# Performance work log

Measured on AMD Instinct MI355X. Metric: run time of the kernel, lower is better.

Reference implementation:

```python
"""Two-layer hybrid diffusion backbone over latent tokens with an un-noised context prefix.

Each layer is a single sandwich-normalised, adaLN-modulated mixer sub-layer whose mixing
width is split into two parallel head groups that read the same normalised input:
  group A: bidirectional Griffin RG-LRU (width-4 directional short conv + gated linear recurrence),
  group B: Conformer convolution module (GLU -> axial depthwise conv width 31 -> LayerNorm -> swish).
Each group is multiplied by its own SiLU gate path (Mamba-style widening); the groups are
concatenated and passed through one output projection.

Inputs:  x (BATCH, SEQ, D_MODEL), c (BATCH, D_MODEL), ctx (BATCH, CTX_LEN, D_MODEL), c_ctx (D_MODEL,)
         plus per-layer parameters stacked on a leading DEPTH axis.
Output:  latent stream (BATCH, SEQ, D_MODEL).
"""
import jax, jax.numpy as jnp
from jax import lax

D_MODEL = 1024
BATCH = 2
SEQ = 8192
DEPTH = 2

GRID_W = 64
CTX_LEN = 256
N_DIR = 2
LRU_WIDTH = 512
LRU_HEADS = 8
LRU_HEAD_DIM = LRU_WIDTH // LRU_HEADS
LRU_CONV = 4
LRU_C = 8.0
CONV_WIDTH = 512
CONV_K = 31
CONV_PAD = CONV_K // 2
MIX_WIDTH = LRU_WIDTH + CONV_WIDTH
IN_WIDTH = 2 * LRU_WIDTH + 3 * CONV_WIDTH
EPS = 1e-6


def rms_norm(x, g):
    xf = x.astype(jnp.float32)
    y = xf * lax.rsqrt(jnp.mean(xf * xf, axis=-1, keepdims=True) + EPS)
    return (y * g.astype(jnp.float32)).astype(x.dtype)


def layer_norm(x, g, b):
    xf = x.astype(jnp.float32)
    xc = xf - jnp.mean(xf, axis=-1, keepdims=True)
    var = jnp.mean(xc * xc, axis=-1, keepdims=True)
    return (xc * lax.rsqrt(var + EPS) * g.astype(jnp.float32) + b.astype(jnp.float32)).astype(x.dtype)


def depthwise_conv1d(u, taps, pad):
    return lax.conv_general_dilated(
        u, taps[:, None, :].astype(u.dtype), window_strides=(1,), padding=[pad],
        dimension_numbers=('NWC', 'WIO', 'NWC'), feature_group_count=u.shape[-1])


def rglru_coeffs(v, w_r, b_r, w_i, b_i, lam):
    bn, t, _ = v.shape
    vh = v.reshape(bn, t, LRU_HEADS, LRU_HEAD_DIM)
    r = jax.nn.sigmoid((jnp.einsum('bthi,hij->bthj', vh, w_r).reshape(bn, t, LRU_WIDTH) + b_r).astype(jnp.float32))
    i = jax.nn.sigmoid((jnp.einsum('bthi,hij->bthj', vh, w_i).reshape(bn, t, LRU_WIDTH) + b_i).astype(jnp.float32))
    log_a = -LRU_C * r * jax.nn.softplus(-lam.astype(jnp.float32))
    a = jnp.exp(log_a)
    b = jnp.sqrt(-jnp.expm1(2.0 * log_a)) * (i * v.astype(jnp.float32))
    return a, b


def linear_scan(a, b, h0, reverse):
    if reverse:
        a = jnp.flip(a, axis=1)
        b = jnp.flip(b, axis=1)

    def combine(left, right):
        return (left[0] * right[0], right[0] * left[1] + right[1])

    a_cum, h = lax.associative_scan(combine, (a, b), axis=1)
    h = h + a_cum * h0[:, None, :]
    h_last = h[:, -1]
    if reverse:
        h = jnp.flip(h, axis=1)
    return h, h_last


def rglru_branch(vc_in, vx_in, conv_w, conv_b, w_r, b_r, w_i, b_i, lam):
    out_c = jnp.zeros(vc_in.shape, jnp.float32)
    out_x = jnp.zeros(vx_in.shape, jnp.float32)
    for d in range(N_DIR):
        pad = (LRU_CONV - 1, 0) if d == 0 else (0, LRU_CONV - 1)
        vc = depthwise_conv1d(vc_in, conv_w[d], pad) + conv_b[d]
        ac, bc = rglru_coeffs(vc, w_r[d], b_r[d], w_i[d], b_i[d], lam[d])
        h0 = jnp.zeros((vc.shape[0], LRU_WIDTH), jnp.float32)
        hc, hc_last = linear_scan(ac, bc, h0, reverse=(d == 1))
        vx = depthwise_conv1d(vx_in, conv_w[d], pad) + conv_b[d]
        ax, bx = rglru_coeffs(vx, w_r[d], b_r[d], w_i[d], b_i[d], lam[d])
        hx, _ = linear_scan(ax, bx, hc_last, reverse=(d == 1))
        out_c = out_c + hc
        out_x = out_x + hx
    return out_c, out_x


def conformer_latent(val, glu, dw_w, dw_b, ln_g, ln_b, rows):
    v = val * jax.nn.sigmoid(glu)
    bn = v.shape[0]
    half = CONV_WIDTH // 2
    grid = v.reshape(bn, rows, GRID_W, CONV_WIDTH)
    taps_h = dw_w[:, :half][None, :, None, :].astype(v.dtype)
    taps_v = dw_w[:, half:][:, None, None, :].astype(v.dtype)
    yh = lax.conv_general_dilated(grid[..., :half], taps_h, (1, 1), [(0, 0), (CONV_PAD, CONV_PAD)],
                                  dimension_numbers=('NHWC', 'HWIO', 'NHWC'), feature_group_count=half)
    yv = lax.conv_general_dilated(grid[..., half:], taps_v, (1, 1), [(CONV_PAD, CONV_PAD), (0, 0)],
                                  dimension_numbers=('NHWC', 'HWIO', 'NHWC'), feature_group_count=half)
    y = jnp.concatenate([yh, yv], axis=-1).reshape(bn, rows * GRID_W, CONV_WIDTH) + dw_b
    return jax.nn.silu(layer_norm(y, ln_g, ln_b))


def conformer_context(val, glu, dw_w, dw_b, ln_g, ln_b):
    v = val * jax.nn.sigmoid(glu)
    y = depthwise_conv1d(v, dw_w, (CONV_PAD, CONV_PAD)) + dw_b
    return jax.nn.silu(layer_norm(y, ln_g, ln_b))


def hybrid_layer(x, xc, c_act, cctx_act, w_mod, b_mod, g_pre, g_post, w_in, conv_a_w, conv_a_b,
                 w_rgate, b_rgate, w_igate, b_igate, lru_lambda, dw_w, dw_b, ln_g, ln_b, w_out,
                 rows, update_ctx):
    mod_x = (c_act @ w_mod + b_mod)[:, None, :]
    mod_c = (cctx_act @ w_mod + b_mod)[None, None, :]
    shift_x, scale_x, gate_x = jnp.split(mod_x, 3, axis=-1)
    shift_c, scale_c, gate_c = jnp.split(mod_c, 3, axis=-1)

    hx = rms_norm(x, g_pre) * (1.0 + scale_x) + shift_x
    hc = rms_norm(xc, g_pre) * (1.0 + scale_c) + shift_c

    splits = [LRU_WIDTH, 2 * LRU_WIDTH, 2 * LRU_WIDTH + CONV_WIDTH, 2 * LRU_WIDTH + 2 * CONV_WIDTH]
    ux = hx @ w_in
    a_val_x, a_gate_x, b_val_x, b_glu_x, b_gate_x = jnp.split(ux, splits, axis=-1)
    if update_ctx:
        uc = hc @ w_in
        a_val_c, a_gate_c, b_val_c, b_glu_c, b_gate_c = jnp.split(uc, splits, axis=-1)
    else:
        a_val_c = hc @ w_in[:, :LRU_WIDTH]

    rec_c, rec_x = rglru_branch(a_val_c, a_val_x, conv_a_w, conv_a_b, w_rgate, b_rgate,
                                w_igate, b_igate, lru_lambda)
    conv_x = conformer_latent(b_val_x, b_glu_x, dw_w, dw_b, ln_g, ln_b, rows)

    mix_x = jnp.concatenate([rec_x.astype(x.dtype) * jax.nn.silu(a_gate_x),
                             conv_x * jax.nn.silu(b_gate_x)], axis=-1) @ w_out
    x = x + gate_x * rms_norm(mix_x, g_post)

    if update_ctx:
        conv_c = conformer_context(b_val_c, b_glu_c, dw_w, dw_b, ln_g, ln_b)
        mix_c = jnp.concatenate([rec_c.astype(xc.dtype) * jax.nn.silu(a_gate_c),
                                 conv_c * jax.nn.silu(b_gate_c)], axis=-1) @ w_out
        xc = xc + gate_c * rms_norm(mix_c, g_post)
    return x, xc


def setup_inputs(seed: int = 0) -> dict:
    key = jax.random.key(seed)
    ks = jax.random.split(key, 24)
    D = D_MODEL
    f32 = jnp.float32
    nrm = lambda k, shape, s: jax.random.normal(k, shape, f32) * s
    x = nrm(ks[0], (BATCH, SEQ, D), 1.0)
    c = nrm(ks[1], (BATCH, D), 1.0)
    ctx = nrm(ks[2], (BATCH, CTX_LEN, D), 1.0)
    c_ctx = nrm(ks[3], (D,), 1.0)
    w_mod = nrm(ks[4], (DEPTH, D, 3 * D), 0.5 * D ** -0.5)
    b_mod = nrm(ks[5], (DEPTH, 3 * D), 0.02)
    g_pre = 1.0 + nrm(ks[6], (DEPTH, D), 0.02)
    g_post = 1.0 + nrm(ks[7], (DEPTH, D), 0.02)
    w_in = nrm(ks[8], (DEPTH, D, IN_WIDTH), D ** -0.5)
    conv_a_w = nrm(ks[9], (DEPTH, N_DIR, LRU_CONV, LRU_WIDTH), LRU_CONV ** -0.5)
    conv_a_b = nrm(ks[10], (DEPTH, N_DIR, LRU_WIDTH), 0.02)
    w_rgate = nrm(ks[11], (DEPTH, N_DIR, LRU_HEADS, LRU_HEAD_DIM, LRU_HEAD_DIM), LRU_HEAD_DIM ** -0.5)
    b_rgate = nrm(ks[12], (DEPTH, N_DIR, LRU_WIDTH), 0.02)
    w_igate = nrm(ks[13], (DEPTH, N_DIR, LRU_HEADS, LRU_HEAD_DIM, LRU_HEAD_DIM), LRU_HEAD_DIM ** -0.5)
    b_igate = nrm(ks[14], (DEPTH, N_DIR, LRU_WIDTH), 0.02)
    u = jax.random.uniform(ks[15], (DEPTH, N_DIR, LRU_WIDTH), f32, 0.9, 0.999)
    a0 = u ** (1.0 / LRU_C)
    lru_lambda = jnp.log(a0) - jnp.log1p(-a0)
    dw_w = nrm(ks[16], (DEPTH, CONV_K, CONV_WIDTH), CONV_K ** -0.5)
    dw_b = nrm(ks[17], (DEPTH, CONV_WIDTH), 0.02)
    ln_g = 1.0 + nrm(ks[18], (DEPTH, CONV_WIDTH), 0.02)
    ln_b = nrm(ks[19], (DEPTH, CONV_WIDTH), 0.02)
    w_out = nrm(ks[20], (DEPTH, MIX_WIDTH, D), MIX_WIDTH ** -0.5)
    return {"x": x, "c": c, "ctx": ctx, "c_ctx": c_ctx, "w_mod": w_mod, "b_mod": b_mod,
            "g_pre": g_pre, "g_post": g_post, "w_in": w_in, "conv_a_w": conv_a_w,
            "conv_a_b": conv_a_b, "w_rgate": w_rgate, "b_rgate": b_rgate, "w_igate": w_igate,
            "b_igate": b_igate, "lru_lambda": lru_lambda, "dw_w": dw_w, "dw_b": dw_b,
            "ln_g": ln_g, "ln_b": ln_b, "w_out": w_out}


def reference(x, c, ctx, c_ctx, w_mod, b_mod, g_pre, g_post, w_in, conv_a_w, conv_a_b,
              w_rgate, b_rgate, w_igate, b_igate, lru_lambda, dw_w, dw_b, ln_g, ln_b, w_out):
    rows = x.shape[1] // GRID_W
    c_act = jax.nn.silu(c)
    cctx_act = jax.nn.silu(c_ctx)
    xc = ctx
    for l in range(DEPTH):
        x, xc = hybrid_layer(x, xc, c_act, cctx_act, w_mod[l], b_mod[l], g_pre[l], g_post[l], w_in[l],
                             conv_a_w[l], conv_a_b[l], w_rgate[l], b_rgate[l], w_igate[l], b_igate[l],
                             lru_lambda[l], dw_w[l], dw_b[l], ln_g[l], ln_b[l], w_out[l],
                             rows, update_ctx=(l < DEPTH - 1))
    return x
```

## Files before the change

kernel.hip:

```cpp
#include <hip/hip_runtime.h>
#include <hip/hip_cooperative_groups.h>
#include <cstdio>
#include <cstdint>
namespace cg = cooperative_groups;
#define MK_PER_PHASE 0
namespace pg8 {
#define PG8_LAS __attribute__((address_space(3)))
typedef unsigned short bf16_t;
typedef short bf16x8 __attribute__((ext_vector_type(8)));
typedef float f32x4 __attribute__((ext_vector_type(4)));
typedef unsigned u32x4 __attribute__((ext_vector_type(4)));
constexpr int BM = 256, BK = 64, HALF = 128, HTB = HALF * BK * 2  , STAGE_BYTES = 8 * HTB, NXCD = 8, WGM = 8;

__host__ __device__ __forceinline__ int lds_byte(int r, int c) { const int st = (r >> 4) * 2 + (c >> 5), rr = r & 15, cc = c & 31, ob = rr * 64 + cc * 2; return st * 1024 + (ob ^ (((ob >> 9) & 1) << 5)); }
__host__ __device__ __forceinline__ void stage_rc(int b, int& R, int& C) { const int st = b / 1024, sb = b % 1024, swz = sb ^ (((sb >> 9) & 1) << 5); R = (st >> 1) * 16 + swz / 64; C = (st & 1) * 32 + (swz % 64) / 2; }
__host__ __device__ __forceinline__ int perm32(int rho) { const int n = rho >> 4, i = rho & 15; return 8 * (i >> 2) + 4 * n + (i & 3); }

struct Unit { int pm, pn; };
struct Gemm { const bf16_t* A; const bf16_t* Bt; int M, N, K; };

struct StaticOrder {
    int nM, nN, nwg, G, c;
    __host__ __device__ void init(int M, int N, int G_, int c_) { nM = M / BM; nN = N / BM; nwg = nM * nN; G = G_; c = c_; }
    __host__ __device__ bool next(int i, Unit& u) const {
// ... 269 lines not shown
            *(LAS f32x4*)(part + (0 * 64 + ks) * 32 + cq * 4) = acc0;
            *(LAS f32x4*)(part + (1 * 64 + ks) * 32 + cq * 4) = acc1;
            *(LAS f32x4*)(part + (2 * 64 + ks) * 32 + cq * 4) = acc2;
            __syncthreads();
            if (tid < 96) { const int v = tid >> 5, col = tid & 31; float s = a.in[I_BMOD][l * 3072 + n0 + col];
                for (int k2 = 0; k2 < 64; ++k2) s += part[(v * 64 + k2) * 32 + col];
                MOD[(l * 3 + v) * 3072 + n0 + col] = s; }
            __syncthreads();
        }
    }
    { float* SP8 = (float*)(ws + WS_SP8); for (int idx = bx * NTHR + tid; idx < 2048; idx += G * NTHR) SP8[idx] = -8.0f * log1pf(__expf(-a.in[I_LAM][idx])); }
    {
        v4u* GWF = (v4u*)(ws + WS_GWF);
        for (int idx = bx * NTHR + tid; idx < 32768; idx += G * NTHR) {
            const int ln = idx & 63, kk = (idx >> 6) & 1, ct = (idx >> 7) & 3, h = (idx >> 9) & 7, g = (idx >> 12) & 1, d = (idx >> 13) & 1, l = idx >> 14;
            const float* W = (g == 0 ? a.in[I_WR] : a.in[I_WI]) + (size_t)(((l * 2 + d) * 8 + h) * 64) * 64;
            const int k0 = 32 * kk + 8 * (ln >> 4), col = 16 * ct + (ln & 15);
            float e[8];
#pragma unroll
            for (int j = 0; j < 8; ++j) e[j] = W[(k0 + j) * 64 + col];
            v4u o; o.x = pk2(e[0], e[1]); o.y = pk2(e[2], e[3]); o.z = pk2(e[4], e[5]); o.w = pk2(e[6], e[7]);
            GWF[idx] = o;
        }
    }
    {
        LAS float* scr = (LAS float*)(lds + wave * 16384);
        const int gw = bx * NWAVES + wave, NGW = G * NWAVES;
        constexpr int I_1 = (1024 / 64) * (NIN / 32), I_2 = (1024 / 64) * (1024 / 32), NITEMS = 2 * (I_1 + I_2);
        bf16* BT1 = (bf16*)(ws + WS_BT1); bf16* BT2 = (bf16*)(ws + WS_BT2);
        for (int it = gw; it < NITEMS; it += NGW) {
            int r = it;
            if (r < I_1) { p0_transpose_item(a.in[I_WIN], 1024, NIN, BT1, scr, r, lane, true); continue; } r -= I_1;
            if (r < I_1) { p0_transpose_item(a.in[I_WIN] + (size_t)1024 * NIN, 1024, NIN, BT1 + (size_t)NIN * 1024, scr, r, lane, true); continue; } r -= I_1;
            if (r < I_2) { p0_transpose_item(a.in[I_WOUT], 1024, 1024, BT2, scr, r, lane, false); continue; } r -= I_2;
            p0_transpose_item(a.in[I_WOUT] + (size_t)1024 * 1024, 1024, 1024, BT2 + (size_t)1024 * 1024, scr, r, lane, false);
        }
    }
}

__device__ __forceinline__ void norm_phase(const Args& a, int mode, int lane, int wave) {
    unsigned char* ws = a.ws;
    const float* MOD = (const float*)(ws + WS_MOD); const bf16* MIX = (const bf16*)(ws + WS_MIX); const float* SSQ = (const float*)(ws + WS_SSQ);
    float* XC1 = (float*)(ws + WS_XC1); bf16* H = (bf16*)(ws + WS_H);
    const int gw = blockIdx.x * NWAVES + wave, NGW = gridDim.x * NWAVES;
    const int nrows = (mode == 2) ? MLAT : MROWS, lu = (mode == 1) ? 0 : 1, ln = (mode == 0) ? 0 : 1;
    for (int row = gw; row < nrows; row += NGW) {
        const int vsel = row < MLAT ? (row >> 13) : 2;
        const float* src;
        if (mode == 2) src = a.out + (size_t)row * 1024;
        else src = row < MLAT ? a.in[I_X] + (size_t)row * 1024 : a.in[I_CTX] + (size_t)(row - MLAT) * 1024;
        f32x4 v[4];
#pragma unroll
        for (int j = 0; j < 4; ++j) v[j] = *((const f32x4*)src + lane + 64 * j);
        if (mode >= 1) {
            const float sp = lane < 16 ? SSQ[(size_t)row * 16 + lane] : 0.f;
            const float rstd = rsqrtf(wave_sum(sp) * (1.0f / 1024.0f) + EPSF);
            const float* gate = MOD + (lu * 3 + vsel) * 3072 + 2048; const float* gp = a.in[I_GPOST] + lu * 1024;
#pragma unroll
            for (int j = 0; j < 4; ++j) { const v2u mq = *((const v2u*)(MIX + (size_t)row * 1024) + lane + 64 * j); const f32x4 mx = {bflo(mq.x), bfhi(mq.x), bflo(mq.y), bfhi(mq.y)};
                const f32x4 gt = *((const f32x4*)gate + lane + 64 * j), gv = *((const f32x4*)gp + lane + 64 * j);
                v[j] += gt * (mx * rstd * gv); }
            float* dst = row < MLAT ? a.out + (size_t)row * 1024 : XC1 + (size_t)(row - MLAT) * 1024;
#pragma unroll
            for (int j = 0; j < 4; ++j) *((f32x4*)dst + lane + 64 * j) = v[j];
        }
        if (mode <= 1) {
            float s = 0.f;
#pragma unroll
            for (int j = 0; j < 4; ++j) s += (v[j].x * v[j].x + v[j].y * v[j].y) + (v[j].z * v[j].z + v[j].w * v[j].w);
            const float r = rsqrtf(wave_sum(s) * (1.0f / 1024.0f) + EPSF);
            const float* shift = MOD + (ln * 3 + vsel) * 3072; const float* scale = shift + 1024; const float* gpre = a.in[I_GPRE] + ln * 1024;
            v2u* o8 = (v2u*)(H + (size_t)row * 1024);
#pragma unroll
            for (int j = 0; j < 4; ++j) { const f32x4 sh = *((const f32x4*)shift + lane + 64 * j), sc = *((const f32x4*)scale + lane + 64 * j), gv = *((const f32x4*)gpre + lane + 64 * j);
                const f32x4 hv = v[j] * r * gv * (sc + 1.0f) + sh;
                v2u w; w.x = pk2(hv.x, hv.y); w.y = pk2(hv.z, hv.w); o8[lane + 64 * j] = w; }
        }
    }
}

__device__ __forceinline__ void conv16(const LAS unsigned* vt, const float (&w0)[31], const float (&w1)[31], float b0, float b1, bf16* ybase, size_t ystride) {
#pragma unroll 1
    for (int tq = 0; tq < 4; ++tq) {
        const LAS unsigned* vq = vt + tq * 4 * 128;
        float a0[4], a1[4];
#pragma unroll
        for (int t = 0; t < 4; ++t) { a0[t] = b0; a1[t] = b1; }
#pragma unroll
        for (int rr = 0; rr < 34; ++rr) { const unsigned u = vq[rr * 128]; const float lo = bflo(u), hi = bfhi(u);
#pragma unroll
            for (int t = 0; t < 4; ++t) { const int k = rr - t; if (k >= 0 && k < 31) { a0[t] += w0[k] * lo; a1[t] += w1[k] * hi; } }
            if ((rr & 7) == 7) asm volatile("" ::: "memory"); }
#pragma unroll
        for (int t = 0; t < 4; ++t) *(unsigned*)(ybase + (size_t)(tq * 4 + t) * ystride) = cvtpk(a0[t], a1[t]);
    }
}
__device__ __forceinline__ v4u glu8(const v4u vq, const v4u gq) {
    v4u o;
    o.x = pk2(bflo(vq.x) * sigmoidf_(bflo(gq.x)), bfhi(vq.x) * sigmoidf_(bfhi(gq.x)));
    o.y = pk2(bflo(vq.y) * sigmoidf_(bflo(gq.y)), bfhi(vq.y) * sigmoidf_(bfhi(gq.y)));
    o.z = pk2(bflo(vq.z) * sigmoidf_(bflo(gq.z)), bfhi(vq.z) * sigmoidf_(bfhi(gq.z)));
    o.w = pk2(bflo(vq.w) * sigmoidf_(bflo(gq.w)), bfhi(vq.w) * sigmoidf_(bfhi(gq.w)));
    return o;
}
__device__ __forceinline__ void hconv_unit(const Args& a, LAS unsigned char* lds, int l, int r0, int g, int vlo, int vhi, int tid) {
    const bf16* U = (const bf16*)(a.ws + WS_U); bf16* Y = (bf16*)(a.ws + WS_Y);
    LAS unsigned* VT = (LAS unsigned*)lds;
    {
        v4u vq[6];
#pragma unroll
        for (int it = 0; it < 6; ++it) { const int i = tid + it * NTHR, rr = i >> 5, ch = i & 31, row = r0 - 15 + rr; const bool ok = i < 94 * 32 && row >= vlo && row < vhi;
            vq[it] = *(const v4u*)(U + (size_t)(ok ? row : r0) * NIN + 1024 + g * 256 + ch * 8); }
#pragma unroll
        for (int it = 0; it < 6; ++it) { const int i = tid + it * NTHR, rr = i >> 5, ch = i & 31, row = r0 - 15 + rr; const bool ok = row >= vlo && row < vhi;
            if (i < 94 * 32) { const v4u z = {0u, 0u, 0u, 0u}; *(LAS v4u*)(VT + rr * 128 + ch * 4) = ok ? vq[it] : z; } }
    }
    __syncthreads();
    int p = tid & 127; asm volatile("" : "+v"(p));
    const int tg = tid >> 7, c0 = g * 256 + 2 * p;
    float w0[31], w1[31];
#pragma unroll
    for (int k = 0; k < 31; ++k) { const float2 w = *(const float2*)(a.in[I_DWW] + (size_t)(l * 31 + k) * 512 + c0); w0[k] = w.x; w1[k] = w.y; }
    const float2 bb = *(const float2*)(a.in[I_DWB] + l * 512 + c0);
    conv16(VT + (tg * 16) * 128 + p, w0, w1, bb.x, bb.y, Y + (size_t)(r0 + tg * 16) * 512 + c0, 512);
    __syncthreads();
}
__device__ __forceinline__ void vconv_unit(const Args& a, LAS unsigned char* lds, int l, int b, int w, int tid) {
    const bf16* U = (const bf16*)(a.ws + WS_U); bf16* Y = (bf16*)(a.ws + WS_Y);
    LAS unsigned* VT = (LAS unsigned*)lds;
#pragma unroll 1
    for (int hb = 0; hb < 2; ++hb) {
        v4u vq[5];
#pragma unroll
        for (int it = 0; it < 5; ++it) { const int i = tid + (hb * 5 + it) * NTHR, rr = i >> 5, ch = i & 31, gr = rr - 15; const bool ok = i < 158 * 32 && gr >= 0 && gr < 128;
            vq[it] = *(const v4u*)(U + (size_t)(b * SEQ + (ok ? gr : 0) * 64 + w) * NIN + 1024 + 256 + ch * 8); }
#pragma unroll
        for (int it = 0; it < 5; ++it) { const int i = tid + (hb * 5 + it) * NTHR, rr = i >> 5, ch = i & 31, gr = rr - 15; const bool ok = gr >= 0 && gr < 128;
            if (i < 158 * 32) { const v4u z = {0u, 0u, 0u, 0u}; *(LAS v4u*)(VT + rr * 128 + ch * 4) = ok ? vq[it] : z; } }
    }
    __syncthreads();
    int p = tid & 127; asm volatile("" : "+v"(p));
    const int tg = tid >> 7, c0 = 256 + 2 * p;
    float w0[31], w1[31];
#pragma unroll
    for (int k = 0; k < 31; ++k) { const float2 wv = *(const float2*)(a.in[I_DWW] + (size_t)(l * 31 + k) * 512 + c0); w0[k] = wv.x; w1[k] = wv.y; }
    const float2 bb = *(const float2*)(a.in[I_DWB] + l * 512 + c0);
#pragma unroll 1
    for (int half = 0; half < 2; ++half) {
        const int tb = tg * 32 + half * 16;
        conv16(VT + tb * 128 + p, w0, w1, bb.x, bb.y, Y + (size_t)(b * SEQ + tb * 64 + w) * 512 + c0, (size_t)64 * 512);
    }
    __syncthreads();
}
__device__ __forceinline__ void ln_rows(const Args& a, int l, int nrows, int lane, int wave) {
    const bf16* U = (const bf16*)(a.ws + WS_U); const bf16* Y = (const bf16*)(a.ws + WS_Y); bf16* MIXIN = (bf16*)(a.ws + WS_MIXIN);
    const int gw = blockIdx.x * NWAVES + wave, NGW = gridDim.x * NWAVES, c0 = lane * 8;
    float lg[8], lb[8];
#pragma unroll
    for (int e = 0; e < 8; ++e) { lg[e] = a.in[I_LNG][l * 512 + c0 + e]; lb[e] = a.in[I_LNB][l * 512 + c0 + e]; }
    for (int row = gw; row < nrows; row += NGW) {
        const v4u yq = *(const v4u*)(Y + (size_t)row * 512 + c0); const v4u gq = *(const v4u*)(U + (size_t)row * NIN + 2048 + c0);
        float y[8] = {bflo(yq.x), bfhi(yq.x), bflo(yq.y), bfhi(yq.y), bflo(yq.z), bfhi(yq.z), bflo(yq.w), bfhi(yq.w)};
        const float gt[8] = {bflo(gq.x), bfhi(gq.x), bflo(gq.y), bfhi(gq.y), bflo(gq.z), bfhi(gq.z), bflo(gq.w), bfhi(gq.w)};
        float s = 0.f;
#pragma unroll
        for (int e = 0; e < 8; ++e) s += y[e];
        const float mean = wave_sum(s) * (1.0f / 512.0f); float q = 0.f;
#pragma unroll
        for (int e = 0; e < 8; ++e) { y[e] -= mean; q += y[e] * y[e]; }
        const float rstd = rsqrtf(wave_sum(q) * (1.0f / 512.0f) + EPSF);
        float o[8];
#pragma unroll
        for (int e = 0; e < 8; ++e) o[e] = siluf_(y[e] * rstd * lg[e] + lb[e]) * gt[e];
        v4u w; w.x = pk2(o[0], o[1]); w.y = pk2(o[2], o[3]); w.z = pk2(o[4], o[5]); w.w = pk2(o[6], o[7]);
        *(v4u*)(MIXIN + (size_t)row * 1024 + 512 + c0) = w;
    }
}

constexpr int RG_GW = 0, RG_FOLD = 32768, RG_F8 = 36864, RG_CAR = 40960, RG_WAVE = 57344, RG_WAVE_BYTES = 12544;
constexpr int NP16 = 4 * NPJ;
__device__ __forceinline__ float fsig(float x) { return __builtin_amdgcn_rcpf(1.0f + __expf(-x)); }

template <bool FINAL, int D>
__device__ __forceinline__ void rg_sweep(const Args& a, LAS unsigned char* lds, LAS unsigned char* wl, int l, int b, int h, int r0, int seg_lo, int seg_hi, int pj, bool is_ctx, int w, int lane) {
    const bf16* U = (const bf16*)(a.ws + WS_U); bf16* MIXIN = (bf16*)(a.ws + WS_MIXIN);
    float* AGGA = (float*)(a.ws + WS_AGGA); float* AGGB = (float*)(a.ws + WS_AGGB); float* A16 = (float*)(a.ws + WS_A16); float* B16 = (float*)(a.ws + WS_B16);
    LAS float* VCW = (LAS float*)wl; LAS unsigned* HBW = (LAS unsigned*)(wl + 4352);
    const LAS v4u* GWL = (const LAS v4u*)(lds + RG_GW) + (D * 2) * 8 * 64 + lane;
    const LAS float* CAR = (const LAS float*)(lds + RG_CAR);
    const int fr = lane & 15, fq = lane >> 4, cp = lane & 31, rh = lane >> 5;
    float2 cw[4];
#pragma unroll
    for (int k = 0; k < 4; ++k) cw[k] = *(const float2*)(a.in[I_CAW] + (size_t)((l * 2 + D) * 4 + k) * 512 + 64 * h + 2 * cp);
    const float2 cbv = *(const float2*)(a.in[I_CAB] + (l * 2 + D) * 512 + 64 * h + 2 * cp);
    float brv[4], biv[4], sp8[4], Hc[4], Ac[4];
    const int p16own = 4 * pj + (D ? 3 - fq : fq);
#pragma unroll
    for (int ct = 0; ct < 4; ++ct) { const int c = 16 * ct + fr, pidx = (l * 2 + D) * 512 + 64 * h + c;
        brv[ct] = a.in[I_BR][pidx]; biv[ct] = a.in[I_BI][pidx]; sp8[ct] = ((const float*)(a.ws + WS_SP8))[pidx];
        Hc[ct] = 0.f; Ac[ct] = 1.f;
        if (FINAL) {
            if (is_ctx) { const size_t base = (size_t)((b * 2 + D) * NP16) * 512 + 64 * h + c; float S = 0.f;
                for (int i = 0; i < p16own; ++i) S = A16[base + (size_t)i * 512] * S + B16[base + (size_t)i * 512];
                Hc[ct] = S; }
            else Hc[ct] = CAR[(D * 32 + (D ? 31 - (4 * w + fq) : 4 * w + fq)) * 64 + c];
        } }
    const bf16* ub = U + 64 * h + 2 * cp;
    unsigned Wd[2][7], nx[2][4];
#pragma unroll
    for (int q = 0; q < 2; ++q) { const int g = 2 * rh + q;
#pragma unroll
        for (int j = 0; j < 3; ++j) { const int row = r0 + 16 * g + (D ? 16 + j : j - 3); const bool ok = row >= seg_lo && row < seg_hi; const int rc = ok ? row : r0;
            const unsigned v = *(const unsigned*)(ub + (size_t)rc * NIN); Wd[q][D ? j : 4 + j] = ok ? v : 0u; }
#pragma unroll
        for (int j = 0; j < 4; ++j) nx[q][j] = *(const unsigned*)(ub + (size_t)(r0 + 16 * g + 4 * (D ? 3 : 0) + j) * NIN); }
#pragma unroll 1
    for (int ti = 0; ti < 4; ++ti) {
        const int tile = D ? 3 - ti : ti;
        int zo = 0; asm volatile("" : "+v"(zo));
        const LAS v4u* GWLt = GWL + zo;
        v4u g0 = {0u, 0u, 0u, 0u}, g1 = g0; size_t orow = 0;
        if (FINAL && D == 0) { orow = (size_t)(r0 + 16 * (fr >> 2) + 4 * tile + (fr & 3)); const bf16* gp = U + orow * NIN + 512 + 64 * h + 16 * fq; g0 = *(const v4u*)gp; g1 = *(const v4u*)(gp + 8); }
#pragma unroll
        for (int q = 0; q < 2; ++q) {
            if (D == 0) { Wd[q][0] = Wd[q][4]; Wd[q][1] = Wd[q][5]; Wd[q][2] = Wd[q][6]; Wd[q][3] = nx[q][0]; Wd[q][4] = nx[q][1]; Wd[q][5] = nx[q][2]; Wd[q][6] = nx[q][3]; }
            else { Wd[q][4] = Wd[q][0]; Wd[q][5] = Wd[q][1]; Wd[q][6] = Wd[q][2]; Wd[q][0] = nx[q][0]; Wd[q][1] = nx[q][1]; Wd[q][2] = nx[q][2]; Wd[q][3] = nx[q][3]; } }
        if (ti < 3) { const int tn = D ? 2 - ti : ti + 1;
#pragma unroll
            for (int q = 0; q < 2; ++q)
#pragma unroll
                for (int j = 0; j < 4; ++j) nx[q][j] = *(const unsigned*)(ub + (size_t)(r0 + 16 * (2 * rh + q) + 4 * tn + j) * NIN); }
#pragma unroll
        for (int q = 0; q < 2; ++q)
#pragma unroll
            for (int jj = 0; jj < 4; ++jj) { float v0 = cbv.x, v1 = cbv.y;
#pragma unroll
                for (int k = 0; k < 4; ++k) { const unsigned u = Wd[q][jj + k]; v0 += cw[k].x * bflo(u); v1 += cw[k].y * bfhi(u); }
                *(LAS f32x2v*)(VCW + (4 * (2 * rh + q) + jj) * 68 + 2 * cp) = (f32x2v){v0, v1}; }
        bf16x8 af[2];
#pragma unroll
        for (int kk = 0; kk < 2; ++kk) { const LAS float* vp = VCW + fr * 68 + 32 * kk + 8 * fq; const f32x4 x0 = *(const LAS f32x4*)vp, x1 = *(const LAS f32x4*)(vp + 4);
            v4u pk; pk.x = cvtpk(x0.x, x0.y); pk.y = cvtpk(x0.z, x0.w); pk.z = cvtpk(x1.x, x1.y); pk.w = cvtpk(x1.z, x1.w); af[kk] = __builtin_bit_cast(bf16x8, pk); }
        float vcv[4][4];
#pragma unroll
        for (int ct = 0; ct < 4; ++ct)
#pragma unroll
            for (int jj = 0; jj < 4; ++jj) vcv[ct][jj] = VCW[(4 * fq + jj) * 68 + 16 * ct + fr];
        f32x4 accr[4], acci[4];
#pragma unroll
        for (int ct = 0; ct < 4; ++ct) { accr[ct] = (f32x4){0.f, 0.f, 0.f, 0.f}; acci[ct] = accr[ct];
#pragma unroll
            for (int kk = 0; kk < 2; ++kk) { const bf16x8 br = __builtin_bit_cast(bf16x8, GWLt[(ct * 2 + kk) * 64]), bi = __builtin_bit_cast(bf16x8, GWLt[(8 + ct * 2 + kk) * 64]);
                accr[ct] = __builtin_amdgcn_mfma_f32_16x16x32_bf16(af[kk], br, accr[ct], 0, 0, 0); acci[ct] = __builtin_amdgcn_mfma_f32_16x16x32_bf16(af[kk], bi, acci[ct], 0, 0, 0); } }
        float hsum[4][4];
#pragma unroll
        for (int ct = 0; ct < 4; ++ct) { float aa[4], bb[4];
            const float nbr = -1.44269504f * brv[ct], nbi = -1.44269504f * biv[ct];
#pragma unroll
            for (int p = 0; p < 2; ++p) {
                f32x2v xr = (f32x2v){accr[ct][2 * p], accr[ct][2 * p + 1]} * -1.44269504f + nbr, xi = (f32x2v){acci[ct][2 * p], acci[ct][2 * p + 1]} * -1.44269504f + nbi;
                xr = __builtin_elementwise_min(xr, (f32x2v){60.f, 60.f}); xi = __builtin_elementwise_min(xi, (f32x2v){60.f, 60.f});
                f32x2v d1, d2; d1.x = __builtin_amdgcn_exp2f(xr.x); d1.y = __builtin_amdgcn_exp2f(xr.y); d2.x = __builtin_amdgcn_exp2f(xi.x); d2.y = __builtin_amdgcn_exp2f(xi.y);
                d1 = d1 + 1.0f; d2 = d2 + 1.0f; const f32x2v m = d1 * d2; f32x2v inv; inv.x = __builtin_amdgcn_rcpf(m.x); inv.y = __builtin_amdgcn_rcpf(m.y);
                const f32x2v r = d2 * inv, ig = d1 * inv, la = r * sp8[ct], x2 = la + la, le = la * 1.44269504f;
                const f32x2v pom = -x2 * (x2 * (x2 * (x2 * (x2 * 0.0083333338f + 0.041666668f) + 0.16666667f) + 0.5f) + 1.0f);
                f32x2v av; av.x = __builtin_amdgcn_exp2f(le.x); av.y = __builtin_amdgcn_exp2f(le.y);
                const f32x2v o2 = 1.0f - av * av; f32x2v om; om.x = x2.x > -0.25f ? pom.x : o2.x; om.y = x2.y > -0.25f ? pom.y : o2.y;
                om = __builtin_elementwise_max(om, (f32x2v){0.f, 0.f});
                f32x2v sq; sq.x = __builtin_amdgcn_sqrtf(om.x); sq.y = __builtin_amdgcn_sqrtf(om.y);
                const f32x2v bv = sq * (ig * (f32x2v){vcv[ct][2 * p], vcv[ct][2 * p + 1]});
                aa[2 * p] = av.x; aa[2 * p + 1] = av.y; bb[2 * p] = bv.x; bb[2 * p + 1] = bv.y; }
            float hh = Hc[ct], A4 = 1.f;
#pragma unroll
            for (int ji = 0; ji < 4; ++ji) { const int jj = D ? 3 - ji : ji; hh = aa[jj] * hh + bb[jj]; A4 *= aa[jj]; hsum[ct][jj] = hh; }
            Hc[ct] = hh; if (!FINAL) Ac[ct] *= A4; }
        if (FINAL) {
            if (D == 1) {
#pragma unroll
                for (int ct = 0; ct < 4; ++ct)
#pragma unroll
                    for (int jp = 0; jp < 2; ++jp) HBW[(tile * 8 + ct * 2 + jp) * 64 + lane] = cvtpk(hsum[ct][2 * jp], hsum[ct][2 * jp + 1]);
            } else {
#pragma unroll
                for (int ct = 0; ct < 4; ++ct)
#pragma unroll
                    for (int jp = 0; jp < 2; ++jp) { const unsigned hb = HBW[(tile * 8 + ct * 2 + jp) * 64 + lane];
                        VCW[(4 * fq + 2 * jp) * 68 + 16 * ct + fr] = hsum[ct][2 * jp] + bflo(hb); VCW[(4 * fq + 2 * jp + 1) * 68 + 16 * ct + fr] = hsum[ct][2 * jp + 1] + bfhi(hb); }
                const size_t row = orow;
                const f32x4 s0 = *(const LAS f32x4*)(VCW + fr * 68 + 16 * fq), s1 = *(const LAS f32x4*)(VCW + fr * 68 + 16 * fq + 4), s2 = *(const LAS f32x4*)(VCW + fr * 68 + 16 * fq + 8), s3 = *(const LAS f32x4*)(VCW + fr * 68 + 16 * fq + 12);
                v4u o0, o1;
                o0.x = cvtpk(s0.x * bflo(g0.x), s0.y * bfhi(g0.x)); o0.y = cvtpk(s0.z * bflo(g0.y), s0.w * bfhi(g0.y)); o0.z = cvtpk(s1.x * bflo(g0.z), s1.y * bfhi(g0.z)); o0.w = cvtpk(s1.z * bflo(g0.w), s1.w * bfhi(g0.w));
                o1.x = cvtpk(s2.x * bflo(g1.x), s2.y * bfhi(g1.x)); o1.y = cvtpk(s2.z * bflo(g1.y), s2.w * bfhi(g1.y)); o1.z = cvtpk(s3.x * bflo(g1.z), s3.y * bfhi(g1.z)); o1.w = cvtpk(s3.z * bflo(g1.w), s3.w * bfhi(g1.w));
                bf16* op = MIXIN + row * 1024 + 64 * h + 16 * fq; *(v4u*)op = o0; *(v4u*)(op + 8) = o1;
            }
        }
    }
    if (!FINAL) {
#pragma unroll
        for (int ct = 0; ct < 4; ++ct) { const int c = 16 * ct + fr;
            const size_t i16 = (size_t)((b * 2 + D) * NP16 + p16own) * 512 + 64 * h + c; A16[i16] = Ac[ct]; B16[i16] = Hc[ct];
            float Ag[4], Bg[4];
#pragma unroll
            for (int g = 0; g < 4; ++g) { Ag[g] = __shfl(Ac[ct], fr + 16 * g); Bg[g] = __shfl(Hc[ct], fr + 16 * g); }
            float run = 0.f;
#pragma unroll
            for (int gi = 0; gi < 4; ++gi) { const int g = D ? 3 - gi : gi; run = Ag[g] * run + Bg[g]; }
            if (fq == 0) { const size_t idx = (size_t)((b * 2 + D) * NPJ + pj) * 512 + 64 * h + c; AGGA[idx] = (Ag[0] * Ag[1]) * (Ag[2] * Ag[3]); AGGB[idx] = run; } }
    }
}

template <bool FINAL>
__device__ __forceinline__ void rg_run(const Args& a, LAS unsigned char* lds, int l, int rn, int tid, int lane, int wave) {
    const bool is_ctx = rn >= 256; const int bh = is_ctx ? rn - 256 : rn >> 4, b = bh >> 3, h = bh & 7, cgp = is_ctx ? 0 : (rn & 15);
    { const v4u* GWF = (const v4u*)(a.ws + WS_GWF); LAS v4u* GWL = (LAS v4u*)(lds + RG_GW);
#pragma unroll
      for (int i = tid; i < 2048; i += NTHR) { const int d = i >> 10, g = (i >> 9) & 1, rest = i & 511; GWL[i] = GWF[(size_t)((((l * 2 + d) * 2 + g) * 8 + h) * 8) * 64 + rest]; } }
    const int P0f = 4 + 8 * cgp, P0b = 124 - 8 * cgp;
    if (FINAL && !is_ctx) {
        const float* AGGA = (const float*)(a.ws + WS_AGGA); const float* AGGB = (const float*)(a.ws + WS_AGGB); const float* A16 = (const float*)(a.ws + WS_A16); const float* B16 = (const float*)(a.ws + WS_B16);
        const int d = tid >> 8, s = (tid >> 6) & 3, c = tid & 63, P0 = d ? P0b : P0f, lo = (P0 * s) >> 2, hi = (P0 * (s + 1)) >> 2;
        const size_t b16 = (size_t)((b * 2 + d) * NP16 + 4 * P0 + 8 * s) * 512 + 64 * h + c; float ai8[8], bi8[8];
#pragma unroll
        for (int i = 0; i < 8; ++i) { ai8[i] = A16[b16 + (size_t)i * 512]; bi8[i] = B16[b16 + (size_t)i * 512]; }
        const size_t base = (size_t)((b * 2 + d) * NPJ) * 512 + 64 * h + c; float A = 1.f, Bv = 0.f;
#pragma unroll 8
        for (int i = lo; i < hi; ++i) { const float ai = AGGA[base + (size_t)i * 512], bi = AGGB[base + (size_t)i * 512]; Bv = ai * Bv + bi; A *= ai; }
        LAS float* FO = (LAS float*)(lds + RG_FOLD); LAS float* F8 = (LAS float*)(lds + RG_F8); LAS float* CAR = (LAS float*)(lds + RG_CAR);
        FO[((d * 4 + s) * 64 + c) * 2] = A; FO[((d * 4 + s) * 64 + c) * 2 + 1] = Bv;
        float A8 = 1.f, B8 = 0.f;
#pragma unroll
        for (int i = 0; i < 8; ++i) { B8 = ai8[i] * B8 + bi8[i]; A8 *= ai8[i]; }
        F8[((d * 4 + s) * 64 + c) * 2] = A8; F8[((d * 4 + s) * 64 + c) * 2 + 1] = B8;
        __syncthreads();
        float S = 0.f;
#pragma unroll
        for (int s2 = 0; s2 < 4; ++s2) S = FO[((d * 4 + s2) * 64 + c) * 2] * S + FO[((d * 4 + s2) * 64 + c) * 2 + 1];
#pragma unroll
        for (int s2 = 0; s2 < 3; ++s2) if (s2 < s) S = F8[((d * 4 + s2) * 64 + c) * 2] * S + F8[((d * 4 + s2) * 64 + c) * 2 + 1];
#pragma unroll
        for (int i = 0; i < 8; ++i) { CAR[(d * 32 + 8 * s + i) * 64 + c] = S; S = ai8[i] * S + bi8[i]; }
    }
    __syncthreads();
    if (wave < (is_ctx ? 4 : 8)) {
        const int j = is_ctx ? wave : 8 * cgp + wave;
        const int seg_lo = is_ctx ? MLAT + b * CTXL : b * SEQ, seg_hi = seg_lo + (is_ctx ? CTXL : SEQ), r0 = seg_lo + 64 * j;
        const int pjf = is_ctx ? j : 4 + j, pjb = is_ctx ? 3 - j : 131 - j;
        LAS unsigned char* wl = lds + RG_WAVE + wave * RG_WAVE_BYTES;
        rg_sweep<FINAL, 1>(a, lds, wl, l, b, h, r0, seg_lo, seg_hi, pjb, is_ctx, wave, lane);
        rg_sweep<FINAL, 0>(a, lds, wl, l, b, h, r0, seg_lo, seg_hi, pjf, is_ctx, wave, lane);
    }
    __syncthreads();
}

#define RLX_AGENT __ATOMIC_RELAXED, __HIP_MEMORY_SCOPE_AGENT


#define XB_TMO      128
#define XB_XCNT(j)  (256  + 64 * (j))
#define XB_XSUB(j)  (1280 + 64 * (j))
#define XB_XGEN(j)  (2304 + 64 * (j))
#define XB_TOP      3328
#define XB_TOPGEN   3392
#define XCD_BAR_WORDS 3456
#define XB_SPIN_CAP (1u << 18)

__device__ __forceinline__ unsigned xb_ld(unsigned* p)              { return __hip_atomic_load(p, __ATOMIC_RELAXED, __HIP_MEMORY_SCOPE_AGENT); }
__device__ __forceinline__ unsigned xb_add(unsigned* p, unsigned v) { return __hip_atomic_fetch_add(p, v, __ATOMIC_RELAXED, __HIP_MEMORY_SCOPE_AGENT); }
__device__ __forceinline__ unsigned xb_xcc_id() { return (unsigned)__builtin_amdgcn_s_getreg((3 << 11) | 20) & 0xFu; }
#define XB_SPIN(cond, bar) do { unsigned _sp = 0; while (cond) { __builtin_amdgcn_s_sleep(1); \
    if ((++_sp & 255u) == 0u) { if (xb_ld(&(bar)[XB_TMO])) break; if (_sp > XB_SPIN_CAP) { atomicAdd(&(bar)[XB_TMO], 1u); break; } } } } while (0)

struct XcdBarrier {
    unsigned* bar; unsigned x;
    volatile LAS unsigned* st;
};

__device__ __forceinline__ XcdBarrier xcd_barrier_post(unsigned* bar, volatile LAS unsigned* st) {
    XcdBarrier b; b.bar = bar; b.x = xb_xcc_id(); b.st = st;
    if (threadIdx.x == 0) (void)xb_add(&bar[XB_XCNT(b.x)], 1u);
    return b;
}
__device__ __forceinline__ void xcd_barrier_complete(unsigned* bar, unsigned x, unsigned& nloc, unsigned& nx) {
    const unsigned G = gridDim.x * gridDim.y * gridDim.z;
    unsigned sum, cnt, mine, sp = 0u;
    for (;;) {
        sum = 0u; cnt = 0u; mine = 0u;
#pragma unroll
        for (unsigned j = 0; j < 16; ++j) { const unsigned c = xb_ld(&bar[XB_XCNT(j)]); sum += c; cnt += (c > 0u) ? 1u : 0u; mine = (j == x) ? c : mine; }
        if (sum == G) break;
        __builtin_amdgcn_s_sleep(1);
        if ((++sp & 255u) == 0u) { if (xb_ld(&bar[XB_TMO])) break; if (sp > XB_SPIN_CAP) { atomicAdd(&bar[XB_TMO], 1u); break; } }
    }
    nloc = mine > 0u ? mine : 1u; nx = cnt > 0u ? cnt : 1u;
}

__device__ __forceinline__ void xcd_barrier(const XcdBarrier& b) {
    asm volatile("s_waitcnt vmcnt(0)" ::: "memory");
    __syncthreads();
    if (threadIdx.x == 0) {
        unsigned* bar = b.bar;
        __builtin_amdgcn_s_waitcnt(0);
        unsigned nloc = b.st[0], nx = b.st[1];
        if (nloc == 0u) { xcd_barrier_complete(bar, b.x, nloc, nx); b.st[0] = nloc; b.st[1] = nx; }
        const unsigned old = xb_add(&bar[XB_XSUB(b.x)], 1u);
        const unsigned gen = old / nloc;
        if (old + 1u == (gen + 1u) * nloc) {
            __builtin_amdgcn_fence(__ATOMIC_RELEASE, "agent");
            asm volatile("s_waitcnt vmcnt(0)" ::: "memory");
            const unsigned og = xb_add(&bar[XB_TOP], 1u);
            const unsigned tg = og / nx;
            if (og + 1u == (tg + 1u) * nx) xb_add(&bar[XB_TOPGEN], 1u);
            else XB_SPIN(xb_ld(&bar[XB_TOPGEN]) == tg, bar);
            __builtin_amdgcn_fence(__ATOMIC_ACQUIRE, "agent");
            xb_add(&bar[XB_XGEN(b.x)], 1u);
            asm volatile("s_waitcnt vmcnt(0)" ::: "memory");
        } else {
            XB_SPIN(xb_ld(&bar[XB_XGEN(b.x)]) == gen, bar);
            __builtin_amdgcn_fence(__ATOMIC_ACQUIRE, "agent");
            asm volatile("s_waitcnt vmcnt(0)" ::: "memory");
        }
    }
    __syncthreads();
}

__device__ __forceinline__ void layer_phases(int l, const Args& args, LAS unsigned char* lds, const int tid0, const int lo, const int hi, const XcdBarrier& xbar) {
    const int G = gridDim.x; unsigned char* ws = args.ws;
    const int pb = 1 + 5 * l;
#define LAUNDER() int tid = tid0; asm volatile("" : "+v"(tid)); const int lane = tid & 63, wave = __builtin_amdgcn_readfirstlane(tid >> 6); int bx = blockIdx.x; asm volatile("" : "+s"(bx)); (void)lane; (void)wave; (void)bx
#define IN(k) (lo <= (k) && (k) < hi)
#define SEAM(k) do { if (IN(k) && IN((k) + 1)) { xcd_barrier(xbar); } } while (0)
        if (IN(pb)) { LAUNDER(); norm_phase(args, l, lane, wave); }
        SEAM(pb);
        if (IN(pb + 1)) { LAUNDER();
            pg8::Gemm g{(const pg8::bf16_t*)(ws + WS_H), (const pg8::bf16_t*)(ws + WS_BT1) + (size_t)l * NIN * 1024, MROWS, NIN, 1024};
            pg8::StaticOrder S; S.init(MROWS, NIN, G, bx);
            pg8::EpiU E{(pg8::bf16_t*)(ws + WS_U)};
            pg8::gemm_phase<pg8::EpiU, pg8::StaticOrder, true, true>(lds, g, S, E);
        }
        SEAM(pb + 1);
        if (IN(pb + 2)) { LAUNDER();
            const int nrun = (bx >= G - 16) ? 2 : 1;
#pragma unroll 1
            for (int k = 0; k < nrun; ++k) rg_run<false>(args, lds, l, k == 0 ? bx : 256 + (G - 1 - bx), tid, lane, wave);
            const int n_h = 256 + (l == 0 ? 16 : 0), n_conv = 128 + n_h;
            const int GC = G - 16;
            for (int un = bx; un < n_conv && bx < GC; un += GC) {
                if (un < 128) { vconv_unit(args, lds, l, un >> 6, un & 63, tid); }
                else { const int hu = un - 128;
                    if (hu < 256) hconv_unit(args, lds, l, hu * 64, 0, hu * 64, hu * 64 + 64, tid);
                    else { const int cu = hu - 256, cc = cu >> 1, g = cu & 1, bb = cc >> 2; hconv_unit(args, lds, l, MLAT + cc * 64, g, MLAT + bb * CTXL, MLAT + bb * CTXL + CTXL, tid); } }
            }
        }
        SEAM(pb + 2);
        if (IN(pb + 3)) { LAUNDER();
            const int nrun = (l == 0 && bx >= G - 16) ? 2 : 1;
#pragma unroll 1
            for (int k = 0; k < nrun; ++k) rg_run<true>(args, lds, l, k == 0 ? bx : 256 + (G - 1 - bx), tid, lane, wave);
            ln_rows(args, l, (l == 0) ? MROWS : MLAT, lane, wave);
        }
        SEAM(pb + 3);
        if (IN(pb + 4)) { LAUNDER();
            const int M2 = (l == 0) ? MROWS : MLAT;
            pg8::Gemm g{(const pg8::bf16_t*)(ws + WS_MIXIN), (const pg8::bf16_t*)(ws + WS_BT2) + (size_t)l * 1024 * 1024, M2, 1024, 1024};
            pg8::StaticOrder S; S.init(M2, 1024, G, bx);
            pg8::EpiMix E{(pg8::bf16_t*)(ws + WS_MIX), (float*)(ws + WS_SSQ)};
            pg8::gemm_phase<pg8::EpiMix, pg8::StaticOrder, true, true>(lds, g, S, E);
        }
        SEAM(pb + 4);
#undef IN
#undef SEAM
#undef LAUNDER
}

__global__ void __launch_bounds__(NTHR, 2) fwd_megakernel(Args args) {
    extern __shared__ __attribute__((aligned(16))) unsigned char lds_raw[];
    LAS unsigned char* lds = (LAS unsigned char*)lds_raw;
    const int tid = threadIdx.x, lane = tid & 63, wave = __builtin_amdgcn_readfirstlane(tid >> 6);
    const int G = gridDim.x, bx = blockIdx.x;
    unsigned char* ws = args.ws;
    const int lo = args.ph_lo, hi = args.ph_hi;
    if (args.coop == 2) cg::this_grid().sync();
    volatile LAS unsigned* MISC = (volatile LAS unsigned*)(lds + MISC_OFF);
    if (tid < 64) MISC[tid] = 0u;
    __syncthreads();
    XcdBarrier xbar; xbar.bar = (unsigned*)(ws + WS_CTL); xbar.x = 0; xbar.st = nullptr;
    if (args.coop == 1) xbar = xcd_barrier_post((unsigned*)(ws + WS_CTL), MISC + 8);
#define IN(k) (lo <= (k) && (k) < hi)
#define SEAM(k) do { if (IN(k) && IN((k) + 1)) { xcd_barrier(xbar); } } while (0)

    if (IN(0)) { p0_prologue(args, lds, tid, lane, wave); }
    SEAM(0);
#pragma unroll 1
    for (int l = 0; l < 2; ++l) { int lo_ = l; asm volatile("" : "+s"(lo_)); layer_phases(lo_, args, lds, tid, lo, hi, xbar); }
    if (IN(11)) { norm_phase(args, 2, lane, wave); }
#undef IN
#undef SEAM
}

#ifndef MK_PER_PHASE
#define MK_PER_PHASE 0
#endif
extern "C" void kernel_launch(void* const* d_in, const int* in_sizes, int n_in, void* d_out, int out_size, void* d_ws, size_t ws_size, hipStream_t stream) {
    static int grid = 0;
    if (grid == 0) {
        if (n_in != 21 || out_size != MLAT * DM || ws_size < WS_END) { fprintf(stderr, "kernel_launch: unexpected shapes (n_in %d, out %d, ws %zu)\n", n_in, out_size, ws_size); grid = -1; return; }
        int dev = 0, cus = 0, per_cu = 0;
        if (hipGetDevice(&dev) != hipSuccess || hipDeviceGetAttribute(&cus, hipDeviceAttributeMultiprocessorCount, dev) != hipSuccess) { grid = -1; return; }
        if (hipFuncSetAttribute((const void*)fwd_megakernel, hipFuncAttributeMaxDynamicSharedMemorySize, LDS_BYTES) != hipSuccess) { fprintf(stderr, "kernel_launch: hipFuncSetAttribute failed\n"); grid = -1; return; }
        if (hipOccupancyMaxActiveBlocksPerMultiprocessor(&per_cu, (const void*)fwd_megakernel, NTHR, LDS_BYTES) != hipSuccess || per_cu < 1) { fprintf(stderr, "kernel_launch: occupancy query says %d\n", per_cu); per_cu = 1; }
        (void)hipGetLastError();
        grid = cus;
    }
    if (grid < 0) return;
    if (hipMemsetAsync((char*)d_ws + WS_CTL, 0, CTL_ZERO_BYTES, stream) != hipSuccess) { fprintf(stderr, "kernel_launch: memset failed\n"); return; }
    Args a{};
    for (int i = 0; i < 21; ++i) a.in[i] = (const float*)d_in[i];
    a.out = (float*)d_out; a.ws = (unsigned char*)d_ws;
#if MK_PER_PHASE
    for (int ph = 0; ph < 12; ++ph) { a.ph_lo = ph; a.ph_hi = ph + 1; a.coop = 0;
        hipLaunchKernelGGL(fwd_megakernel, dim3(grid), dim3(NTHR), LDS_BYTES, stream, a); }
#else
    a.ph_lo = 0; a.ph_hi = 12; a.coop = 1;
    void* kargs[] = {&a};
    hipError_t e = hipLaunchCooperativeKernel((const void*)fwd_megakernel, dim3(grid), dim3(NTHR), kargs, LDS_BYTES, stream);
    if (e != hipSuccess) fprintf(stderr, "cooperative launch failed: %s (grid %d)\n", hipGetErrorString(e), grid);
#endif
}
```

Baseline: 768.0 us.

## Unify RG-LRU sweep directions, add polynomial fast path, rebalance LN row blocks

Makes the sweep direction a runtime parameter instead of a template argument, so the backward pass runs the forward code with mirrored row indexing and reversed conv taps. It adds a per-wave check on the softplus scale: when every value is above the threshold, a polynomial replaces the exp2 and select for the decay and its sqrt term. LN rows are moved off the 16 blocks that run an extra RG-LRU unit in layer 0, to balance load. The gain is fewer transcendental ops and less code size, at the cost of tricky index remapping and a polynomial exp that is only accurate for small arguments.

```diff
diff --git a/kernel.hip b/kernel.hip
--- a/kernel.hip
+++ b/kernel.hip
@@ -445,9 +445,10 @@
     }
     __syncthreads();
 }
-__device__ __forceinline__ void ln_rows(const Args& a, int l, int nrows, int lane, int wave) {
+__device__ __forceinline__ void ln_rows(const Args& a, int l, int nrows, int lane, int wave, int nblk) {
     const bf16* U = (const bf16*)(a.ws + WS_U); const bf16* Y = (const bf16*)(a.ws + WS_Y); bf16* MIXIN = (bf16*)(a.ws + WS_MIXIN);
-    const int gw = blockIdx.x * NWAVES + wave, NGW = gridDim.x * NWAVES, c0 = lane * 8;
+    if ((int)blockIdx.x >= nblk) return;
+    const int gw = blockIdx.x * NWAVES + wave, NGW = nblk * NWAVES, c0 = lane * 8;
     float lg[8], lb[8];
 #pragma unroll
     for (int e = 0; e < 8; ++e) { lg[e] = a.in[I_LNG][l * 512 + c0 + e]; lb[e] = a.in[I_LNB][l * 512 + c0 + e]; }
@@ -474,20 +475,21 @@
 constexpr int NP16 = 4 * NPJ;
 __device__ __forceinline__ float fsig(float x) { return __builtin_amdgcn_rcpf(1.0f + __expf(-x)); }
 
-template <bool FINAL, int D>
-__device__ __forceinline__ void rg_sweep(const Args& a, LAS unsigned char* lds, LAS unsigned char* wl, int l, int b, int h, int r0, int seg_lo, int seg_hi, int pj, bool is_ctx, int w, int lane) {
+template <bool FINAL, bool FASTP>
+__device__ __forceinline__ void rg_sweep(const Args& a, LAS unsigned char* lds, LAS unsigned char* wl, int l, int b, int h, int r0, int seg_lo, int seg_hi, int pj, bool is_ctx, int w, int lane, const int D) {
     const bf16* U = (const bf16*)(a.ws + WS_U); bf16* MIXIN = (bf16*)(a.ws + WS_MIXIN);
     float* AGGA = (float*)(a.ws + WS_AGGA); float* AGGB = (float*)(a.ws + WS_AGGB); float* A16 = (float*)(a.ws + WS_A16); float* B16 = (float*)(a.ws + WS_B16);
     LAS float* VCW = (LAS float*)wl; LAS unsigned* HBW = (LAS unsigned*)(wl + 4352);
     const LAS v4u* GWL = (const LAS v4u*)(lds + RG_GW) + (D * 2) * 8 * 64 + lane;
     const LAS float* CAR = (const LAS float*)(lds + RG_CAR);
     const int fr = lane & 15, fq = lane >> 4, cp = lane & 31, rh = lane >> 5;
+    const int rbase = D ? r0 + 63 : r0, rsign = D ? -1 : 1;
     float2 cw[4];
 #pragma unroll
-    for (int k = 0; k < 4; ++k) cw[k] = *(const float2*)(a.in[I_CAW] + (size_t)((l * 2 + D) * 4 + k) * 512 + 64 * h + 2 * cp);
+    for (int k = 0; k < 4; ++k) cw[k] = *(const float2*)(a.in[I_CAW] + (size_t)((l * 2 + D) * 4 + (D ? 3 - k : k)) * 512 + 64 * h + 2 * cp);
     const float2 cbv = *(const float2*)(a.in[I_CAB] + (l * 2 + D) * 512 + 64 * h + 2 * cp);
     float brv[4], biv[4], sp8[4], Hc[4], Ac[4];
-    const int p16own = 4 * pj + (D ? 3 - fq : fq);
+    const int p16own = 4 * pj + fq;
 #pragma unroll
     for (int ct = 0; ct < 4; ++ct) { const int c = 16 * ct + fr, pidx = (l * 2 + D) * 512 + 64 * h + c;
         brv[ct] = a.in[I_BR][pidx]; biv[ct] = a.in[I_BI][pidx]; sp8[ct] = ((const float*)(a.ws + WS_SP8))[pidx];
@@ -496,33 +498,32 @@
             if (is_ctx) { const size_t base = (size_t)((b * 2 + D) * NP16) * 512 + 64 * h + c; float S = 0.f;
                 for (int i = 0; i < p16own; ++i) S = A16[base + (size_t)i * 512] * S + B16[base + (size_t)i * 512];
                 Hc[ct] = S; }
-            else Hc[ct] = CAR[(D * 32 + (D ? 31 - (4 * w + fq) : 4 * w + fq)) * 64 + c];
+            else Hc[ct] = CAR[(D * 32 + 4 * (D ? 7 - w : w) + fq) * 64 + c];
         } }
     const bf16* ub = U + 64 * h + 2 * cp;
     unsigned Wd[2][7], nx[2][4];
 #pragma unroll
     for (int q = 0; q < 2; ++q) { const int g = 2 * rh + q;
 #pragma unroll
-        for (int j = 0; j < 3; ++j) { const int row = r0 + 16 * g + (D ? 16 + j : j - 3); const bool ok = row >= seg_lo && row < seg_hi; const int rc = ok ? row : r0;
-            const unsigned v = *(const unsigned*)(ub + (size_t)rc * NIN); Wd[q][D ? j : 4 + j] = ok ? v : 0u; }
-#pragma unroll
-        for (int j = 0; j < 4; ++j) nx[q][j] = *(const unsigned*)(ub + (size_t)(r0 + 16 * g + 4 * (D ? 3 : 0) + j) * NIN); }
+        for (int j = 0; j < 3; ++j) { const int row = rbase + rsign * (16 * g - 3 + j); const bool ok = row >= seg_lo && row < seg_hi; const int rc = ok ? row : r0;
+            const unsigned v = *(const unsigned*)(ub + (size_t)rc * NIN); Wd[q][4 + j] = ok ? v : 0u; }
+#pragma unroll
+        for (int j = 0; j < 4; ++j) nx[q][j] = *(const unsigned*)(ub + (size_t)(rbase + rsign * (16 * g + j)) * NIN); }
 #pragma unroll 1
     for (int ti = 0; ti < 4; ++ti) {
-        const int tile = D ? 3 - ti : ti;
+        const int tile = ti;
         int zo = 0; asm volatile("" : "+v"(zo));
         const LAS v4u* GWLt = GWL + zo;
         v4u g0 = {0u, 0u, 0u, 0u}, g1 = g0; size_t orow = 0;
         if (FINAL && D == 0) { orow = (size_t)(r0 + 16 * (fr >> 2) + 4 * tile + (fr & 3)); const bf16* gp = U + orow * NIN + 512 + 64 * h + 16 * fq; g0 = *(const v4u*)gp; g1 = *(const v4u*)(gp + 8); }
 #pragma unroll
         for (int q = 0; q < 2; ++q) {
-            if (D == 0) { Wd[q][0] = Wd[q][4]; Wd[q][1] = Wd[q][5]; Wd[q][2] = Wd[q][6]; Wd[q][3] = nx[q][0]; Wd[q][4] = nx[q][1]; Wd[q][5] = nx[q][2]; Wd[q][6] = nx[q][3]; }
-            else { Wd[q][4] = Wd[q][0]; Wd[q][5] = Wd[q][1]; Wd[q][6] = Wd[q][2]; Wd[q][0] = nx[q][0]; Wd[q][1] = nx[q][1]; Wd[q][2] = nx[q][2]; Wd[q][3] = nx[q][3]; } }
-        if (ti < 3) { const int tn = D ? 2 - ti : ti + 1;
+            Wd[q][0] = Wd[q][4]; Wd[q][1] = Wd[q][5]; Wd[q][2] = Wd[q][6]; Wd[q][3] = nx[q][0]; Wd[q][4] = nx[q][1]; Wd[q][5] = nx[q][2]; Wd[q][6] = nx[q][3]; }
+        if (ti < 3) { const int tn = ti + 1;
 #pragma unroll
             for (int q = 0; q < 2; ++q)
 #pragma unroll
-                for (int j = 0; j < 4; ++j) nx[q][j] = *(const unsigned*)(ub + (size_t)(r0 + 16 * (2 * rh + q) + 4 * tn + j) * NIN); }
+                for (int j = 0; j < 4; ++j) nx[q][j] = *(const unsigned*)(ub + (size_t)(rbase + rsign * (16 * (2 * rh + q) + 4 * tn + j)) * NIN); }
 #pragma unroll
         for (int q = 0; q < 2; ++q)
 #pragma unroll
@@ -557,15 +558,17 @@
                 d1 = d1 + 1.0f; d2 = d2 + 1.0f; const f32x2v m = d1 * d2; f32x2v inv; inv.x = __builtin_amdgcn_rcpf(m.x); inv.y = __builtin_amdgcn_rcpf(m.y);
                 const f32x2v r = d2 * inv, ig = d1 * inv, la = r * sp8[ct], x2 = la + la, le = la * 1.44269504f;
                 const f32x2v pom = -x2 * (x2 * (x2 * (x2 * (x2 * 0.0083333338f + 0.041666668f) + 0.16666667f) + 0.5f) + 1.0f);
-                f32x2v av; av.x = __builtin_amdgcn_exp2f(le.x); av.y = __builtin_amdgcn_exp2f(le.y);
-                const f32x2v o2 = 1.0f - av * av; f32x2v om; om.x = x2.x > -0.25f ? pom.x : o2.x; om.y = x2.y > -0.25f ? pom.y : o2.y;
-                om = __builtin_elementwise_max(om, (f32x2v){0.f, 0.f});
+                f32x2v av, om;
+                if (FASTP) { av = la * (la * (la * (la * (la * 0.0083333338f + 0.041666668f) + 0.16666667f) + 0.5f) + 1.0f) + 1.0f; om = pom; }
+                else { av.x = __builtin_amdgcn_exp2f(le.x); av.y = __builtin_amdgcn_exp2f(le.y);
+                    const f32x2v o2 = 1.0f - av * av; om.x = x2.x > -0.25f ? pom.x : o2.x; om.y = x2.y > -0.25f ? pom.y : o2.y;
+                    om = __builtin_elementwise_max(om, (f32x2v){0.f, 0.f}); }
                 f32x2v sq; sq.x = __builtin_amdgcn_sqrtf(om.x); sq.y = __builtin_amdgcn_sqrtf(om.y);
                 const f32x2v bv = sq * (ig * (f32x2v){vcv[ct][2 * p], vcv[ct][2 * p + 1]});
                 aa[2 * p] = av.x; aa[2 * p + 1] = av.y; bb[2 * p] = bv.x; bb[2 * p + 1] = bv.y; }
             float hh = Hc[ct], A4 = 1.f;
 #pragma unroll
-            for (int ji = 0; ji < 4; ++ji) { const int jj = D ? 3 - ji : ji; hh = aa[jj] * hh + bb[jj]; A4 *= aa[jj]; hsum[ct][jj] = hh; }
+            for (int jj = 0; jj < 4; ++jj) { hh = aa[jj] * hh + bb[jj]; A4 *= aa[jj]; hsum[ct][jj] = hh; }
             Hc[ct] = hh; if (!FINAL) Ac[ct] *= A4; }
         if (FINAL) {
             if (D == 1) {
@@ -577,8 +580,9 @@
 #pragma unroll
                 for (int ct = 0; ct < 4; ++ct)
 #pragma unroll
-                    for (int jp = 0; jp < 2; ++jp) { const unsigned hb = HBW[(tile * 8 + ct * 2 + jp) * 64 + lane];
-                        VCW[(4 * fq + 2 * jp) * 68 + 16 * ct + fr] = hsum[ct][2 * jp] + bflo(hb); VCW[(4 * fq + 2 * jp + 1) * 68 + 16 * ct + fr] = hsum[ct][2 * jp + 1] + bfhi(hb); }
+                    for (int jp = 0; jp < 2; ++jp) {
+                        const unsigned hb = HBW[((3 - tile) * 8 + ct * 2 + (1 - jp)) * 64 + fr + 16 * (3 - fq)];
+                        VCW[(4 * fq + 2 * jp) * 68 + 16 * ct + fr] = hsum[ct][2 * jp] + bfhi(hb); VCW[(4 * fq + 2 * jp + 1) * 68 + 16 * ct + fr] = hsum[ct][2 * jp + 1] + bflo(hb); }
                 const size_t row = orow;
                 const f32x4 s0 = *(const LAS f32x4*)(VCW + fr * 68 + 16 * fq), s1 = *(const LAS f32x4*)(VCW + fr * 68 + 16 * fq + 4), s2 = *(const LAS f32x4*)(VCW + fr * 68 + 16 * fq + 8), s3 = *(const LAS f32x4*)(VCW + fr * 68 + 16 * fq + 12);
                 v4u o0, o1;
@@ -597,7 +601,7 @@
             for (int g = 0; g < 4; ++g) { Ag[g] = __shfl(Ac[ct], fr + 16 * g); Bg[g] = __shfl(Hc[ct], fr + 16 * g); }
             float run = 0.f;
 #pragma unroll
-            for (int gi = 0; gi < 4; ++gi) { const int g = D ? 3 - gi : gi; run = Ag[g] * run + Bg[g]; }
+            for (int g = 0; g < 4; ++g) run = Ag[g] * run + Bg[g];
             if (fq == 0) { const size_t idx = (size_t)((b * 2 + D) * NPJ + pj) * 512 + 64 * h + c; AGGA[idx] = (Ag[0] * Ag[1]) * (Ag[2] * Ag[3]); AGGB[idx] = run; } }
     }
 }
@@ -639,8 +643,11 @@
         const int seg_lo = is_ctx ? MLAT + b * CTXL : b * SEQ, seg_hi = seg_lo + (is_ctx ? CTXL : SEQ), r0 = seg_lo + 64 * j;
         const int pjf = is_ctx ? j : 4 + j, pjb = is_ctx ? 3 - j : 131 - j;
         LAS unsigned char* wl = lds + RG_WAVE + wave * RG_WAVE_BYTES;
-        rg_sweep<FINAL, 1>(a, lds, wl, l, b, h, r0, seg_lo, seg_hi, pjb, is_ctx, wave, lane);
-        rg_sweep<FINAL, 0>(a, lds, wl, l, b, h, r0, seg_lo, seg_hi, pjf, is_ctx, wave, lane);
+        const float* SP8 = (const float*)(a.ws + WS_SP8);
+        const bool fast1 = !__any(SP8[(l * 2 + 1) * 512 + 64 * h + lane] < -0.25f), fast0 = !__any(SP8[(l * 2 + 0) * 512 + 64 * h + lane] < -0.25f);
+#pragma unroll 1
+        for (int it = 0; it < 2; ++it) { const int D = 1 - it, pj = D ? pjb : pjf; const bool fast = D ? fast1 : fast0;
+            if (fast) rg_sweep<FINAL, true>(a, lds, wl, l, b, h, r0, seg_lo, seg_hi, pj, is_ctx, wave, lane, D); else rg_sweep<FINAL, false>(a, lds, wl, l, b, h, r0, seg_lo, seg_hi, pj, is_ctx, wave, lane, D); }
     }
     __syncthreads();
 }
@@ -749,7 +756,7 @@
             const int nrun = (l == 0 && bx >= G - 16) ? 2 : 1;
 #pragma unroll 1
             for (int k = 0; k < nrun; ++k) rg_run<true>(args, lds, l, k == 0 ? bx : 256 + (G - 1 - bx), tid, lane, wave);
-            ln_rows(args, l, (l == 0) ? MROWS : MLAT, lane, wave);
+            ln_rows(args, l, (l == 0) ? MROWS : MLAT, lane, wave, (l == 0) ? G - 16 : G);
         }
         SEAM(pb + 3);
         if (IN(pb + 4)) { LAUNDER();
```

After: 744.6 us. -3.0%, faster.
